# Kernel optimization log

Hardware: AMD Instinct MI355X
Metric: run time of the kernel (lower is better)

## Reference

```python
import math
import jax, jax.numpy as jnp
from jax import lax

D_MODEL = 1024
BATCH = 8
SEQ = 2048
DEPTH = 4

HD = 64
N_HEADS = D_MODEL // HD
N_KV = 4
Q_PER_KV = N_HEADS // N_KV
D_A = D_MODEL
D_B = N_HEADS * HD
D_C = D_MODEL
SGU_GROUPS = 8
CHUNK = 128
CONV_W = 3
CMP_LEN = 32
CMP_STRIDE = 16
CMP_HID = 2 * HD
SEL_BLOCK = 64
SEL_TOP_N = 8
WINDOW = 512
Q_BLOCK = 128
D_FF = 3 * D_MODEL
N_BUCKETS = 32
MAX_EXACT = N_BUCKETS // 2
REL_MAX_DIST = 128
N_IN = 3 * D_A + D_B + 6 * N_KV * HD + 3 * N_HEADS + 2 * D_C + 3 * D_MODEL
SCALE = HD ** -0.5
EPS = 1e-6
NEG_INF = -1e30
FORCE = 1e9


def rms_norm(x, g):
    x32 = x.astype(jnp.float32)
    y = x32 * lax.rsqrt(jnp.mean(x32 * x32, axis=-1, keepdims=True) + EPS)
    return (y * g.astype(jnp.float32)).astype(x.dtype)


def layer_norm(x, g, b):
    x32 = x.astype(jnp.float32)
    mu = jnp.mean(x32, axis=-1, keepdims=True)
    var = jnp.mean(jnp.square(x32 - mu), axis=-1, keepdims=True)
    y = (x32 - mu) * lax.rsqrt(var + EPS)
    return (y * g.astype(jnp.float32) + b.astype(jnp.float32)).astype(x.dtype)


def causal_dwconv3(x, w):
    s = x.shape[1]
    xp = jnp.pad(x, ((0, 0), (CONV_W - 1, 0), (0, 0)))
    return sum(w[k] * xp[:, k:k + s] for k in range(CONV_W))


def masked_softmax(logits, mask):
    lg = jnp.where(mask, logits, NEG_INF)
    return jnp.where(mask, jax.nn.softmax(lg, axis=-1), 0.0)


def rel_bucket(dist):
    dist = jnp.maximum(dist, 0)
    log_ratio = jnp.log(jnp.maximum(dist, 1).astype(jnp.float32) / MAX_EXACT) / math.log(REL_MAX_DIST / MAX_EXACT)
    large = MAX_EXACT + (log_ratio * (N_BUCKETS - MAX_EXACT)).astype(jnp.int32)
    return jnp.where(dist < MAX_EXACT, dist, jnp.minimum(large, N_BUCKETS - 1))


def compress_blocks(k, pos_emb, w1, w2):
    b_, g_, s_, _ = k.shape
    n_cmp = (s_ - CMP_LEN) // CMP_STRIDE + 1
    idx = CMP_STRIDE * jnp.arange(n_cmp)[:, None] + jnp.arange(CMP_LEN)[None]
    blocks = (k[:, :, idx] + pos_emb).reshape(b_, g_, n_cmp, CMP_LEN * HD)
    return jax.nn.gelu(blocks @ w1) @ w2


def nsa_mixer(q, kc, vc, ks, vs, kw, vw, gates, rel_bias, cmp_pos, cmp_w1, cmp_w2):
    b_, s_ = q.shape[0], q.shape[1]
    n_qb = s_ // Q_BLOCK
    q = q.reshape(b_, s_, N_KV, Q_PER_KV, HD).transpose(0, 2, 3, 1, 4)
    kc, vc, ks, vs, kw, vw = [a.transpose(0, 2, 1, 3) for a in (kc, vc, ks, vs, kw, vw)]
    k_cmp = compress_blocks(kc, cmp_pos[0], cmp_w1[0], cmp_w2[0])
    v_cmp = compress_blocks(vc, cmp_pos[1], cmp_w1[1], cmp_w2[1])
    n_cmp = k_cmp.shape[2]
    cmp_start = jnp.arange(n_cmp) * CMP_STRIDE
    cmp_end = cmp_start + CMP_LEN - 1
    n_blk = s_ // SEL_BLOCK
    n_sel = min(SEL_TOP_N, n_blk)
    blk_start = jnp.arange(n_blk) * SEL_BLOCK
    overlap = ((cmp_start[:, None] < blk_start[None] + SEL_BLOCK)
               & (cmp_end[:, None] >= blk_start[None])).astype(jnp.float32)
    k_blk = ks.reshape(b_, N_KV, n_blk, SEL_BLOCK, HD)
    v_blk = vs.reshape(b_, N_KV, n_blk, SEL_BLOCK, HD)
    kw_pad = jnp.pad(kw, ((0, 0), (0, 0), (WINDOW, 0), (0, 0)))
    vw_pad = jnp.pad(vw, ((0, 0), (0, 0), (WINDOW, 0), (0, 0)))
    table = rel_bias.astype(jnp.float32)
    table_g = table.reshape(N_BUCKETS, N_KV, Q_PER_KV).transpose(1, 0, 2)
    bi = jnp.arange(b_)[:, None, None, None]
    gi = jnp.arange(N_KV)[None, :, None, None]

    def static_bias(dist):
        return table[rel_bucket(dist)].reshape(dist.shape + (N_KV, Q_PER_KV)).transpose(2, 3, 0, 1)

    def block(args):
        qb, gb, i = args
        t0 = i * Q_BLOCK
        t = t0 + jnp.arange(Q_BLOCK)
        d_c = t[:, None] - cmp_end[None]
        ok_c = d_c >= 0
        lg = jnp.einsum('bgrqd,bgnd->bgrqn', qb, k_cmp).astype(jnp.float32) * SCALE + static_bias(d_c)
        p_c = masked_softmax(lg, ok_c)
        o_c = jnp.einsum('bgrqn,bgnd->bgrqd', p_c.astype(v_cmp.dtype), v_cmp)
        imp = jnp.einsum('bgrqn,nj->bgqj', p_c, overlap)
        cur = t // SEL_BLOCK
        j = jnp.arange(n_blk)
        forced = (j[None] == 0) | (j[None] == cur[:, None]) | (j[None] == cur[:, None] - 1)
        valid = blk_start[None] <= t[:, None]
        score = jnp.where(forced, FORCE, jnp.where(valid, imp, -FORCE))
        top_s, idx = lax.top_k(score, n_sel)
        n_key = n_sel * SEL_BLOCK
        k_g = k_blk[bi, gi, idx].reshape(b_, N_KV, Q_BLOCK, n_key, HD)
        v_g = v_blk[bi, gi, idx].reshape(b_, N_KV, Q_BLOCK, n_key, HD)
        pos = (idx[..., None] * SEL_BLOCK + jnp.arange(SEL_BLOCK)).reshape(b_, N_KV, Q_BLOCK, n_key)
        d_s = t[:, None] - pos
        ok_s = jnp.repeat(top_s >= 0, SEL_BLOCK, axis=-1) & (d_s >= 0)
        bias_s = jnp.moveaxis(table_g[gi, rel_bucket(d_s)], -1, 2)
        lg = jnp.einsum('bgrqd,bgqkd->bgrqk', qb, k_g).astype(jnp.float32) * SCALE + bias_s
        p_s = masked_softmax(lg, ok_s[:, :, None])
        o_s = jnp.einsum('bgrqk,bgqkd->bgrqd', p_s.astype(v_g.dtype), v_g)
        kwb = lax.dynamic_slice_in_dim(kw_pad, t0, WINDOW + Q_BLOCK, axis=2)
        vwb = lax.dynamic_slice_in_dim(vw_pad, t0, WINDOW + Q_BLOCK, axis=2)
        s_pos = t0 - WINDOW + jnp.arange(WINDOW + Q_BLOCK)
        d_w = t[:, None] - s_pos[None]
        ok_w = (d_w >= 0) & (d_w < WINDOW) & (s_pos[None] >= 0)
        lg = jnp.einsum('bgrqd,bgkd->bgrqk', qb, kwb).astype(jnp.float32) * SCALE + static_bias(d_w)
        p_w = masked_softmax(lg, ok_w)
        o_w = jnp.einsum('bgrqk,bgkd->bgrqd', p_w.astype(vwb.dtype), vwb)
        g = gb.reshape(b_, Q_BLOCK, 3, N_KV, Q_PER_KV).transpose(2, 0, 3, 4, 1)[..., None]
        return g[0] * o_c + g[1] * o_s + g[2] * o_w

    q_blocks = q.reshape(b_, N_KV, Q_PER_KV, n_qb, Q_BLOCK, HD).transpose(3, 0, 1, 2, 4, 5)
    g_blocks = gates.reshape(b_, n_qb, Q_BLOCK, 3, N_HEADS).transpose(1, 0, 2, 3, 4)
    out = lax.map(block, (q_blocks, g_blocks, jnp.arange(n_qb)))
    return out.transpose(1, 0, 4, 2, 3, 5).reshape(b_, s_, D_B)


def spatial_gating(u, v, w_s, b_s, g, bn):
    b_, s_, _ = v.shape
    v = layer_norm(v, g, bn).reshape(b_, s_ // CHUNK, CHUNK, SGU_GROUPS, D_C // SGU_GROUPS)
    w = jnp.where(jnp.tril(jnp.ones((CHUNK, CHUNK), dtype=bool)), w_s, 0)
    mixed = jnp.einsum('gts,bcsgk->bctgk', w, v) + b_s.T[:, :, None]
    return u * mixed.reshape(b_, s_, D_C)


def hybrid_mixer(h, rel_bias, w_in, conv_a, cmp_pos, cmp_w1, cmp_w2, sgu_w, sgu_b,
                 sgu_norm_g, sgu_norm_b, w_br_a, w_br_b, w_br_c, w_o):
    b_, s_, _ = h.shape
    proj = h @ w_in
    sizes = [D_A, D_A, D_A, D_B] + [N_KV * HD] * 6 + [3 * N_HEADS, D_C, D_C, D_MODEL, D_MODEL, D_MODEL]
    splits, acc = [], 0
    for sz in sizes[:-1]:
        acc += sz
        splits.append(acc)
    (gate_b, gate_c, val_a, q, kc, vc, ks, vs, kw, vw, g_nsa,
     u_c, v_c, g0, g1, g2) = jnp.split(proj, splits, axis=-1)
    out_a = gate_b * causal_dwconv3(gate_c * val_a, conv_a)
    kv = [a.reshape(b_, s_, N_KV, HD) for a in (kc, vc, ks, vs, kw, vw)]
    out_b = nsa_mixer(q.reshape(b_, s_, N_HEADS, HD), *kv,
                      jax.nn.sigmoid(g_nsa).reshape(b_, s_, 3, N_HEADS),
                      rel_bias, cmp_pos, cmp_w1, cmp_w2)
    out_c = spatial_gating(jax.nn.gelu(u_c), jax.nn.gelu(v_c), sgu_w, sgu_b, sgu_norm_g, sgu_norm_b)
    merged = (jax.nn.sigmoid(g0) * (out_a @ w_br_a)
              + jax.nn.sigmoid(g1) * (out_b @ w_br_b)
              + jax.nn.sigmoid(g2) * (out_c @ w_br_c))
    return merged @ w_o


def conv_ffn(h, w_up, conv_w, w_down):
    gate, val = jnp.split(h @ w_up, 2, axis=-1)
    return (jax.nn.gelu(causal_dwconv3(gate, conv_w)) * val) @ w_down


def setup_inputs(seed: int = 0) -> dict:
    key = jax.random.key(seed)
    ks = jax.random.split(key, 22)
    nrm = lambda k, shape, scale: scale * jax.random.normal(k, shape, jnp.float32)
    L = DEPTH
    return {
        'x': nrm(ks[0], (BATCH, SEQ, D_MODEL), 1.0),
        'rel_bias': nrm(ks[1], (N_BUCKETS, N_HEADS), 0.1),
        'norm_mix': 1.0 + nrm(ks[2], (L, D_MODEL), 0.01),
        'w_in': nrm(ks[3], (L, D_MODEL, N_IN), D_MODEL ** -0.5),
        'conv_a': nrm(ks[4], (L, CONV_W, D_A), CONV_W ** -0.5),
        'cmp_pos': nrm(ks[5], (L, 2, CMP_LEN, HD), 0.1),
        'cmp_w1': nrm(ks[6], (L, 2, CMP_LEN * HD, CMP_HID), (CMP_LEN * HD) ** -0.5),
        'cmp_w2': nrm(ks[7], (L, 2, CMP_HID, HD), CMP_HID ** -0.5),
        'sgu_w': nrm(ks[8], (L, SGU_GROUPS, CHUNK, CHUNK), CHUNK ** -0.5),
        'sgu_b': 1.0 + nrm(ks[9], (L, SGU_GROUPS, CHUNK), 0.01),
        'sgu_norm_g': 1.0 + nrm(ks[10], (L, D_C), 0.01),
        'sgu_norm_b': nrm(ks[11], (L, D_C), 0.01),
        'w_br_a': nrm(ks[12], (L, D_A, D_MODEL), D_A ** -0.5),
        'w_br_b': nrm(ks[13], (L, D_B, D_MODEL), D_B ** -0.5),
        'w_br_c': nrm(ks[14], (L, D_C, D_MODEL), D_C ** -0.5),
        'w_o': nrm(ks[15], (L, D_MODEL, D_MODEL), D_MODEL ** -0.5),
        'norm_ffn': 1.0 + nrm(ks[16], (L, D_MODEL), 0.01),
        'ffn_w_up': nrm(ks[17], (L, D_MODEL, 2 * D_FF), D_MODEL ** -0.5),
        'ffn_conv': nrm(ks[18], (L, CONV_W, D_FF), CONV_W ** -0.5),
        'ffn_w_down': nrm(ks[19], (L, D_FF, D_MODEL), D_FF ** -0.5),
        'norm_final': 1.0 + nrm(ks[20], (D_MODEL,), 0.01),
    }


def reference(x, rel_bias, norm_mix, w_in, conv_a, cmp_pos, cmp_w1, cmp_w2, sgu_w, sgu_b,
              sgu_norm_g, sgu_norm_b, w_br_a, w_br_b, w_br_c, w_o, norm_ffn, ffn_w_up,
              ffn_conv, ffn_w_down, norm_final):
    for l in range(DEPTH):
        h = rms_norm(x, norm_mix[l])
        x = x + hybrid_mixer(h, rel_bias, w_in[l], conv_a[l], cmp_pos[l], cmp_w1[l], cmp_w2[l],
                             sgu_w[l], sgu_b[l], sgu_norm_g[l], sgu_norm_b[l],
                             w_br_a[l], w_br_b[l], w_br_c[l], w_o[l])
        h = rms_norm(x, norm_ffn[l])
        x = x + conv_ffn(h, ffn_w_up[l], ffn_conv[l], ffn_w_down[l])
    return rms_norm(x, norm_final)
```

## Files before the change

kernel.hip:

```cpp
#include <hip/hip_runtime.h>
#include <hip/hip_cooperative_groups.h>
#include <cstdio>
namespace cg = cooperative_groups;

#ifndef PHASE_MASK
#define PHASE_MASK 0x1fff
#endif
#define PHON(k) ((PHASE_MASK >> (k)) & 1)
#ifndef PER_PHASE_LAUNCH
#define PER_PHASE_LAUNCH 0
#endif

#define LAS __attribute__((address_space(3)))
#define DEV __device__ __forceinline__
#define OPQV(x) asm volatile("" : "+v"(x))
#define OPQS(x) asm volatile("" : "+s"(x))
typedef unsigned short bf16_t;
typedef short bf16x8 __attribute__((ext_vector_type(8)));
typedef float f32x4 __attribute__((ext_vector_type(4)));
typedef unsigned u32x4 __attribute__((ext_vector_type(4)));
typedef unsigned u32x2 __attribute__((ext_vector_type(2)));

constexpr int T_ = 16384, S_ = 2048, NP = 11008, NIN = 10800, DFF = 3072;
constexpr int COL_GB = 0, COL_GC = 1024, COL_VA = 2048, COL_Q = 3072, COL_KC = 4096, COL_VC = 4352, COL_KS = 4608, COL_VS = 4864,
// ... 231 lines not shown
        for (int i = 0; i < 8; ++i) { float y[8];
#pragma unroll
            for (int c = 0; c < 8; ++c) {
                const float g0 = acc[i >> 2][0][i & 3][c >> 2][c & 3];
                const float gm1 = i >= 1 ? acc[(i - 1 < 0 ? 0 : i - 1) >> 2][0][(i - 1 < 0 ? 0 : i - 1) & 3][c >> 2][c & 3] : p7[c];
                const float gm2 = i >= 2 ? acc[(i - 2 < 0 ? 0 : i - 2) >> 2][0][(i - 2 < 0 ? 0 : i - 2) & 3][c >> 2][c & 3] : (i == 0 ? p6[c] : p7[c]);
                y[c] = gelu_t(w[0][c] * gm2 + w[1][c] * gm1 + w[2][c] * g0) * acc[i >> 2][1][i & 3][c >> 2][c & 3]; }
            if (!(halo && i < 2)) *(u32x4*)(outp + (size_t)i * DFF) = pack8(y); }
        return true;
    }
};

template <class Epi, class Sched>
DEV void gemm_phase(LAS unsigned char* lds, const Gemm g, const Sched& S, const Epi& E) {
    int tid = threadIdx.x; OPQV(tid);
    const int wid = __builtin_amdgcn_readfirstlane(tid >> 6), lane = tid & 63, wr = wid >> 2, wc = wid & 3, fr = lane & 15, fq = lane >> 4;
    const int K = g.K, nt = K / BK;
    unsigned voffA[2], voffB[2];
#pragma unroll
    for (int i = 0; i < 2; ++i) { int R, C; stage_rc(tid * 16 + i * 8192, R, C); const int Rb = Epi::PERM ? ((R & ~31) + perm32(R & 31)) : R;
        const int Ra = Epi::ROWPERM ? (((R >> 6) * 16 + (R & 15)) * 8 + ((R >> 4) & 3)) : R;
        voffA[i] = (unsigned)(Ra * K + C) * 2u; voffB[i] = (unsigned)(Rb * K + C) * 2u; }
    const size_t kstep = (size_t)(BK * 2);
    const size_t hstep = (size_t)HALF * K * 2;
    const size_t hstepA = Epi::ROWPERM ? (size_t)4 * K * 2 : hstep;
    const size_t tstep = 2 * hstep;
    const unsigned ldsw = (unsigned)wid * 1024u;
    const int aoff = lds_byte(wr * 64 + fr, fq * 8), boff = lds_byte(wc * 32 + fr, fq * 8);
#define PG8_SA(b, h) (((b) * 2 + (h)) * HTB)
#define PG8_SB(b, h) ((4 + (b) * 2 + (h)) * HTB)
#define PG8_STAGE(bufoff, gbase, voff) do { _Pragma("unroll") for (int _i = 0; _i < 2; ++_i) \
        __builtin_amdgcn_global_load_lds((const unsigned*)((const char*)(gbase) + (voff)[_i]), (LAS unsigned*)(lds + (bufoff) + ldsw + _i * 8192), 16, 0, 0); } while (0)
#define PG8_LDA(dst, b, h) do { _Pragma("unroll") for (int m = 0; m < 4; ++m) _Pragma("unroll") for (int k = 0; k < 2; ++k) dst[m][k] = *(const LAS bf16x8*)(lds + PG8_SA(b, h) + aoff + m * 2048 + k * 1024); } while (0)
#define PG8_LDB(dst, b, h) do { _Pragma("unroll") for (int n = 0; n < 2; ++n) _Pragma("unroll") for (int k = 0; k < 2; ++k) dst[n][k] = *(const LAS bf16x8*)(lds + PG8_SB(b, h) + boff + n * 2048 + k * 1024); } while (0)
#define PG8_MMA(ai, bj, At, Bt) do { __builtin_amdgcn_s_setprio(1); _Pragma("unroll") for (int m = 0; m < 4; ++m) _Pragma("unroll") for (int n = 0; n < 2; ++n) _Pragma("unroll") for (int k = 0; k < 2; ++k) \
        acc[ai][bj][m][n] = __builtin_amdgcn_mfma_f32_16x16x32_bf16(Bt[n][k], At[m][k], acc[ai][bj][m][n], 0, 0, 0); __builtin_amdgcn_s_setprio(0); } while (0)
#define PG8_WAIT_V(n) asm volatile("s_waitcnt vmcnt(" #n ")" ::: "memory")
#define PG8_WAIT_L(n) asm volatile("s_waitcnt lgkmcnt(" #n ")" ::: "memory")
#define PG8_BAR __builtin_amdgcn_s_barrier()
#define PG8_SCHED __builtin_amdgcn_sched_barrier(0)
    Unit cur, nxt; int ui = 0;
    if (!S.next(0, cur)) return;
    f32x4 acc[2][2][4][2];
#pragma unroll
    for (int a = 0; a < 2; ++a)
#pragma unroll
        for (int b = 0; b < 2; ++b)
#pragma unroll
            for (int m = 0; m < 4; ++m)
#pragma unroll
                for (int n = 0; n < 2; ++n) acc[a][b][m][n] = (f32x4){0.f, 0.f, 0.f, 0.f};
    bf16x8 At[4][2], B0[2][2], B1[2][2];
    const char* cA = (const char*)g.A + (size_t)cur.pm * tstep; const char* cB = (const char*)g.Bt + (size_t)cur.pn * tstep;
    PG8_STAGE(PG8_SB(0, 0), cB, voffB); PG8_STAGE(PG8_SA(0, 0), cA, voffA); PG8_STAGE(PG8_SB(0, 1), cB + hstep, voffB); PG8_STAGE(PG8_SA(0, 1), cA + hstepA, voffA);
    if (wr == 1) PG8_BAR;
    PG8_WAIT_V(4); PG8_BAR;
    PG8_STAGE(PG8_SB(1, 0), cB + kstep, voffB); PG8_STAGE(PG8_SA(1, 0), cA + kstep, voffA); PG8_STAGE(PG8_SB(1, 1), cB + hstep + kstep, voffB);
    PG8_WAIT_V(6); PG8_BAR;
    for (;;) {
        const bool has_next = S.next(ui + 1, nxt);
        const char* nA = has_next ? (const char*)g.A + (size_t)nxt.pm * tstep : cA; const char* nB = has_next ? (const char*)g.Bt + (size_t)nxt.pn * tstep : cB;
        for (int t = 0; t < nt; t += 2) {
            const bool last = (t == nt - 2);
            const char* a1 = cA + (size_t)(t + 1) * kstep;
            const char* a2 = last ? nA : cA + (size_t)(t + 2) * kstep; const char* b2 = last ? nB : cB + (size_t)(t + 2) * kstep;
            const char* a3 = a2 + kstep; const char* b3 = b2 + kstep;
            PG8_LDB(B0, 0, 0); PG8_SCHED; PG8_LDA(At, 0, 0); PG8_STAGE(PG8_SA(1, 1), a1 + hstepA, voffA);
            PG8_WAIT_L(8); PG8_BAR; PG8_WAIT_L(0); PG8_MMA(0, 0, At, B0); PG8_BAR; PG8_SCHED;
            PG8_LDB(B1, 0, 1); PG8_STAGE(PG8_SB(0, 0), b2, voffB);
            PG8_BAR; PG8_WAIT_L(0); PG8_MMA(0, 1, At, B1); PG8_BAR;
            PG8_LDA(At, 0, 1); PG8_STAGE(PG8_SA(0, 0), a2, voffA);
            PG8_BAR; PG8_WAIT_L(0); PG8_MMA(1, 0, At, B0); PG8_BAR; PG8_SCHED;
            PG8_STAGE(PG8_SB(0, 1), b2 + hstep, voffB);
            PG8_WAIT_V(6); PG8_BAR; PG8_MMA(1, 1, At, B1); PG8_BAR;
            PG8_LDB(B0, 1, 0); PG8_SCHED; PG8_LDA(At, 1, 0); PG8_STAGE(PG8_SA(0, 1), a2 + hstepA, voffA);
            PG8_WAIT_L(8); PG8_BAR; PG8_WAIT_L(0); PG8_MMA(0, 0, At, B0); PG8_BAR; PG8_SCHED;
            PG8_LDB(B1, 1, 1); PG8_STAGE(PG8_SB(1, 0), b3, voffB);
            PG8_BAR; PG8_WAIT_L(0); PG8_MMA(0, 1, At, B1); PG8_BAR;
            PG8_LDA(At, 1, 1); PG8_STAGE(PG8_SA(1, 0), a3, voffA);
            PG8_BAR; PG8_WAIT_L(0); PG8_MMA(1, 0, At, B0); PG8_BAR; PG8_SCHED;
            PG8_STAGE(PG8_SB(1, 1), b3 + hstep, voffB);
            PG8_WAIT_V(6); PG8_BAR; PG8_MMA(1, 1, At, B1); PG8_BAR;
        }
        const bool rst = E(acc, cur, wr, wc, fr, fq);
        if (!has_next) break;
        if (rst) {
#pragma unroll
        for (int a = 0; a < 2; ++a)
#pragma unroll
            for (int b = 0; b < 2; ++b)
#pragma unroll
                for (int m = 0; m < 4; ++m)
#pragma unroll
                    for (int n = 0; n < 2; ++n) acc[a][b][m][n] = (f32x4){0.f, 0.f, 0.f, 0.f}; }
        cur = nxt; cA = nA; cB = nB; ++ui;
    }
    PG8_WAIT_V(0);
    if (wr == 0) PG8_BAR;
    PG8_BAR;
#undef PG8_SA
#undef PG8_SB
#undef PG8_STAGE
#undef PG8_LDA
#undef PG8_LDB
#undef PG8_MMA
#undef PG8_WAIT_V
#undef PG8_WAIT_L
#undef PG8_BAR
#undef PG8_SCHED
}
}

DEV int map_col(int n, int Nsrc, int mode) {
    if (mode == 1) { if (n < 4096) { const int U = n >> 8, c = n & 255; const int fq = (c >> 3) & 3; const int t = (c >> 7) * 2 + ((c >> 2) & 1), ch = 64 * U + ((c >> 5) & 3) * 16 + (fq & 1) * 8 + (fq >> 1) * 4 + (c & 3); return t * 1024 + ch; }
        if (n < 5632) return n;
        if (n < 6656) return 6704 + (n - 5632);
        if (n < 10752) { const int m = n - 6656, U = m >> 8, c = m & 255;
            const int fq = (c >> 3) & 3; const int t = (c >> 7) * 2 + ((c >> 2) & 1), ch = 64 * U + ((c >> 5) & 3) * 16 + (fq & 1) * 8 + (fq >> 1) * 4 + (c & 3);
            return (t == 0 ? 7728 : t == 1 ? 8752 : t == 2 ? 9776 : 5680) + ch; }
        if (n < 10800) return n - 5120; return -1; }
    if (mode == 2) { const int pn = n >> 8, r = n & 255; return r < 128 ? 128 * pn + r : 3072 + 128 * pn + (r - 128); }
    return n < Nsrc ? n : -1;
}
DEV void lds_barrier() { asm volatile("s_waitcnt lgkmcnt(0)" ::: "memory"); __builtin_amdgcn_s_barrier(); asm volatile("" ::: "memory"); }
template <int NW>
DEV void convT(LAS unsigned char* lds, const float* src, int K, int Nsrc, bf16_t* dst, int Npad, int mode, int rot) {
    LAS float* tile = (LAS float*)lds;
    int tid = threadIdx.x; OPQV(tid); const int G = gridDim.x;
    constexpr int PW = NW + 1, NL = NW * 64 / 512, RPI = 512 / NW, TPN = 512 / NW, KS = 64 / TPN;
    const int ntk = K / 64, ntn = Npad / NW, ntiles = ntk * ntn;
    const int n = tid % NW, kr = tid / NW;
    int tix = (blockIdx.x + G - (rot % G)) % G;
    float ld[NL];
    if (tix < ntiles) { const int n0 = (tix / ntk) * NW, k0 = (tix % ntk) * 64; const int sc = map_col(n0 + n, Nsrc, mode);
#pragma unroll
// ... 223 lines not shown
#pragma unroll
    for (int n = 0; n < 8; ++n) acc[n] = (f32x4){0.f, 0.f, 0.f, 0.f};
#pragma unroll
    for (int ks = 0; ks < 4; ++ks) { const int s0 = ks * 32 + g4 * 8;
        float wf[8] = {wa[ks][0], wa[ks][1], wa[ks][2], wa[ks][3], wb[ks][0], wb[ks][1], wb[ks][2], wb[ks][3]};
#pragma unroll
        for (int j = 0; j < 8; ++j) if (s0 + j > t) wf[j] = 0.f;
        const bf16x8 wfr = as_bf16x8(pack8(wf));
#pragma unroll
        for (int n = 0; n < 8; ++n) { const bf16x8 vf = *(const LAS bf16x8*)(lds + ((n * 16 + fr) * 136 + s0) * 2);
            acc[n] = __builtin_amdgcn_mfma_f32_16x16x32_bf16(vf, wfr, acc[n], 0, 0, 0); } }
#pragma unroll
    for (int n = 0; n < 8; ++n) { const int c = g * 128 + n * 16 + g4 * 4;
        u32x2 w; w.x = cvt_pk_bf16(bflo(uu[n].x) * (acc[n][0] + bias), bfhi(uu[n].x) * (acc[n][1] + bias)); w.y = cvt_pk_bf16(bflo(uu[n].y) * (acc[n][2] + bias), bfhi(uu[n].y) * (acc[n][3] + bias));
        *(u32x2*)(OC + tok * 1024 + c) = w; }
    __syncthreads();
}
DEV void phase_actfix(const float* GL, const float* GF, const float* cw, bf16_t* ACT, int pm0, int npm) {
    int tid = threadIdx.x; OPQV(tid);
    for (int idx = tid; idx < npm * 768; idx += 512) {
        const int pm = pm0 + idx / 768, r = idx % 768, t = r / 384, c = (r - t * 384) * 8;
        const bool first = (pm & 7) == 0;
        const float* gf = GF + ((size_t)(pm * 2 + t) * 2) * DFF + c;
        const float* gl = GL + (size_t)(first ? 0 : pm - 1) * 2 * DFF + c;
        const float* gm1p = t == 0 ? gl + DFF : GF + ((size_t)(pm * 2) * 2) * DFF + c;
        const float* gm2p = t == 0 ? gl : gl + DFF;
        float y[8];
#pragma unroll
        for (int hf = 0; hf < 2; ++hf) { const f32x4 g0 = *(const f32x4*)(gf + hf * 4), vv = *(const f32x4*)(gf + DFF + hf * 4);
            f32x4 gm1 = *(const f32x4*)(gm1p + hf * 4), gm2 = *(const f32x4*)(gm2p + hf * 4);
            if (first) { gm2 = (f32x4){0.f, 0.f, 0.f, 0.f}; if (t == 0) gm1 = gm2; }
            const f32x4 w0 = *(const f32x4*)(cw + c + hf * 4), w1 = *(const f32x4*)(cw + DFF + c + hf * 4), w2 = *(const f32x4*)(cw + 2 * DFF + c + hf * 4);
#pragma unroll
            for (int j = 0; j < 4; ++j) y[hf * 4 + j] = gelu_t(w0[j] * gm2[j] + w1[j] * gm1[j] + w2[j] * g0[j]) * vv[j]; }
        *(u32x4*)(ACT + ((size_t)pm * 256 + t) * DFF + c) = pack8(y);
    }
}

constexpr int AT_KS = 0, AT_VT = 18432, AT_BT = 36864, AT_BK = 38944, AT_IMP = 39936, AT_MASK = 72704, AT_IMPF = 72960, AT_RB = 81152, AT_NEXT = 83200;

struct KVRegs { u32x4 k, v; };
DEV KVRegs kv_fetch(const bf16_t* kbase, const bf16_t* vbase, int tid) {
    KVRegs r;
    r.k = *(const u32x4*)(kbase + tid * 8); r.v = *(const u32x4*)(vbase + (tid & 63) * 64 + (tid >> 6) * 8); return r;
}
DEV void kv_store(LAS unsigned char* lds, const KVRegs& r, int buf, int tid) {
    const int key = tid >> 3, c8 = (tid & 7) * 8;
    unsigned kw = AT_KS + buf * 9216 + (key * 72 + c8) * 2, vw = AT_VT + buf * 9216 + ((tid >> 6) * 8 * 72 + (tid & 63)) * 2; OPQV(kw); OPQV(vw);
    *(LAS u32x4*)(lds + kw) = r.k;
#pragma unroll
    for (int j = 0; j < 4; ++j) { *(LAS bf16_t*)(lds + vw + j * 288) = (bf16_t)(r.v[j] & 0xffffu); *(LAS bf16_t*)(lds + vw + j * 288 + 144) = (bf16_t)(r.v[j] >> 16); }
}

DEV void attn_tile(LAS unsigned char* lds, const bf16x8 (&qf)[2][2], int tl, int kpos0, int mode, bool near, bool wedge, bool rowsel, const float (&cbias)[2],
                   unsigned kb, unsigned vb_, unsigned btb, int g4, float (&mrun)[2], float (&lrun)[2], f32x4 (&O)[2][4]) {
    f32x4 sc[2][4];
    float ci[2];
#pragma unroll
    for (int hh = 0; hh < 2; ++hh) { const float mne = mrun[hh] < -1e29f ? 0.f : mrun[hh];
        ci[hh] = (mode == 1 && !rowsel) ? NEG_ : ((near && !wedge) ? -mne : cbias[hh] - mne); }
    {
        bf16x8 kf[4][2];
#pragma unroll
        for (int kt = 0; kt < 4; ++kt) { kf[kt][0] = *(const LAS bf16x8*)(lds + kb + kt * 2304); kf[kt][1] = *(const LAS bf16x8*)(lds + kb + kt * 2304 + 64); }
        __builtin_amdgcn_sched_barrier(0);
#pragma unroll
        for (int kt = 0; kt < 4; ++kt)
#pragma unroll
            for (int hh = 0; hh < 2; ++hh) sc[hh][kt] = __builtin_amdgcn_mfma_f32_16x16x32_bf16(kf[kt][0], qf[hh][0], (f32x4){ci[hh], ci[hh], ci[hh], ci[hh]}, 0, 0, 0);
#pragma unroll
        for (int kt = 0; kt < 4; ++kt)
#pragma unroll
            for (int hh = 0; hh < 2; ++hh) sc[hh][kt] = __builtin_amdgcn_mfma_f32_16x16x32_bf16(kf[kt][1], qf[hh][1], sc[hh][kt], 0, 0, 0);
    }
    if (wedge) {
#pragma unroll
        for (int kt = 0; kt < 4; ++kt)
#pragma unroll
            for (int r = 0; r < 4; ++r) { const bool valid = tl - (kpos0 + kt * 16 + g4 * 4 + r) < 512;
#pragma unroll
                for (int hh = 0; hh < 2; ++hh) sc[hh][kt][r] = valid ? sc[hh][kt][r] : NEG_; }
    } else if (near) {
#pragma unroll
        for (int kt = 0; kt < 4; ++kt)
#pragma unroll
            for (int r = 0; r < 4; ++r) { const int dist = tl - (kpos0 + kt * 16 + g4 * 4 + r);
                const int idx = (dist < -1 ? -1 : (dist > 128 ? 128 : dist)) + 1;
#pragma unroll
                for (int hh = 0; hh < 2; ++hh) sc[hh][kt][r] = sc[hh][kt][r] + *(const LAS float*)(lds + btb + idx * 4 + hh * 520); }
    }
    bf16x8 pf[2][2];
#pragma unroll
    for (int hh = 0; hh < 2; ++hh) {
        float lm = fmaxf(fmaxf(sc[hh][0][0], sc[hh][0][1]), fmaxf(sc[hh][0][2], sc[hh][0][3]));
#pragma unroll
        for (int kt = 1; kt < 4; ++kt) lm = fmaxf(lm, fmaxf(fmaxf(sc[hh][kt][0], sc[hh][kt][1]), fmaxf(sc[hh][kt][2], sc[hh][kt][3])));
        const bool inval = mrun[hh] < -1e29f;
        if (__any(lm > (inval ? -1e29f : 20.f))) {
            float mx = fmaxf(lm, __shfl_xor(lm, 16)); mx = fmaxf(mx, __shfl_xor(mx, 32));
            float d = 0.f, alpha = 1.f;
            if (mx > -1e29f) { d = inval ? mx : fmaxf(mx, 0.f); alpha = inval ? 1.f : __builtin_amdgcn_exp2f(-d); mrun[hh] = inval ? mx : mrun[hh] + d; }
#pragma unroll
            for (int kt = 0; kt < 4; ++kt) sc[hh][kt] = sc[hh][kt] - d;
            lrun[hh] *= alpha;
#pragma unroll
            for (int dt = 0; dt < 4; ++dt) O[hh][dt] = O[hh][dt] * alpha;
        }
        float rs = 0.f;
#pragma unroll
        for (int kt = 0; kt < 4; ++kt)
#pragma unroll
            for (int r = 0; r < 4; ++r) { const float p = __builtin_amdgcn_exp2f(sc[hh][kt][r]); sc[hh][kt][r] = p; rs += p; }
        lrun[hh] += rs;
#pragma unroll
        for (int kc = 0; kc < 2; ++kc) { u32x4 w; w.x = cvt_pk_bf16(sc[hh][2 * kc][0], sc[hh][2 * kc][1]); w.y = cvt_pk_bf16(sc[hh][2 * kc][2], sc[hh][2 * kc][3]);
            w.z = cvt_pk_bf16(sc[hh][2 * kc + 1][0], sc[hh][2 * kc + 1][1]); w.w = cvt_pk_bf16(sc[hh][2 * kc + 1][2], sc[hh][2 * kc + 1][3]); pf[hh][kc] = as_bf16x8(w); }
    }
#pragma unroll
    for (int dt = 0; dt < 4; ++dt)
#pragma unroll
        for (int kc = 0; kc < 2; ++kc) {
            const u32x2 va = *(const LAS u32x2*)(lds + vb_ + dt * 2304 + kc * 64);
            const u32x2 vb = *(const LAS u32x2*)(lds + vb_ + dt * 2304 + kc * 64 + 32);
            const bf16x8 vf = as_bf16x8((u32x4){va.x, va.y, vb.x, vb.y});
#pragma unroll
            for (int hh = 0; hh < 2; ++hh) O[hh][dt] = __builtin_amdgcn_mfma_f32_16x16x32_bf16(vf, pf[hh][kc], O[hh][dt], 0, 0, 0);
        }
}

DEV void attn_item(LAS unsigned char* lds, const bf16_t* P, const bf16_t* QB, const bf16_t* KV, const bf16_t* KC, const bf16_t* VC, const float* rel_bias, bf16_t* OB, int b, int g, int qt) {
    int tid = threadIdx.x; OPQV(tid);
    const int lane = tid & 63, wave = tid >> 6, fr = lane & 15, g4 = lane >> 4;
    const int qs = wave >> 1, hp = wave & 1;
    const int tl = qt * 64 + qs * 16 + fr;
    const size_t tok = (size_t)b * S_ + tl;
    unsigned kb = AT_KS + (fr * 72 + g4 * 8) * 2, vb1 = AT_VT + (fr * 72 + g4 * 4) * 2, vb2 = AT_VT + (fr * 136 + g4 * 4) * 2, btb = AT_BT + hp * 1040;
    OPQV(kb); OPQV(vb1); OPQV(vb2); OPQV(btb);
    LAS float* BT = (LAS float*)(lds + AT_BT);
    const LAS int* BK = (const LAS int*)(lds + AT_BK);
    LAS float* IA = (LAS float*)(lds + AT_IMP);
    LAS float* IB = (LAS float*)(lds + AT_IMP + 16384);
    LAS unsigned* MASK = (LAS unsigned*)(lds + AT_MASK);

    bf16x8 qf[2][2];
#pragma unroll
    for (int hh = 0; hh < 2; ++hh)
#pragma unroll
        for (int ks = 0; ks < 2; ++ks) { float qv[8]; unpack8(*(const u32x4*)(QB + tok * 1024 + (g * 4 + hp * 2 + hh) * 64 + ks * 32 + g4 * 8), qv);
#pragma unroll
            for (int e = 0; e < 8; ++e) qv[e] *= QSC_;
            qf[hh][ks] = as_bf16x8(pack8(qv)); }
    float gate[3][2];
#pragma unroll
    for (int br = 0; br < 3; ++br)
#pragma unroll
        for (int hh = 0; hh < 2; ++hh) gate[br][hh] = bf2f(P[tok * NP + COL_GN + br * 16 + g * 4 + hp * 2 + hh]);
    f32x4 F[2][4];
#pragma unroll
    for (int hh = 0; hh < 2; ++hh)
#pragma unroll
        for (int dt = 0; dt < 4; ++dt) F[hh][dt] = (f32x4){0.f, 0.f, 0.f, 0.f};

    const bf16_t* pbg = KV + (size_t)(b * 4 + g) * S_ * 64;
    KVRegs pre = kv_fetch(pbg + 2 * KV_TENSOR, pbg + 3 * KV_TENSOR, tid);
    {
        const bf16_t* kc = KC + (size_t)(b * 4 + g) * 128 * 64; const bf16_t* vc = VC + (size_t)(b * 4 + g) * 128 * 64;
#pragma unroll
        for (int it = 0; it < 2; ++it) { const int idx = it * 512 + tid, key = idx >> 3, c8 = (idx & 7) * 8;
            const u32x4 kv = *(const u32x4*)(kc + key * 64 + c8); const u32x4 vv = *(const u32x4*)(vc + key * 64 + c8);
            unsigned kw = AT_KS + (key * 72 + c8) * 2, vw = AT_VT + (c8 * 136 + key) * 2; OPQV(kw); OPQV(vw);
            *(LAS u32x4*)(lds + kw) = kv;
#pragma unroll
            for (int j = 0; j < 4; ++j) { *(LAS bf16_t*)(lds + vw + j * 544) = (bf16_t)(vv[j] & 0xffffu); *(LAS bf16_t*)(lds + vw + j * 544 + 272) = (bf16_t)(vv[j] >> 16); } }
        for (int e = tid; e < 4 * 130; e += 512) { const int r = e / 130, k = e - r * 130; BT[e] = k == 0 ? NEG_ : LOG2E_ * *(const LAS float*)(lds + AT_RB + (BK[k - 1] * 16 + g * 4 + r) * 4); }
    }
    __syncthreads();
    {
        const int nkt = min(8, (4 * qt + 2) / 16 + 1);
        float ia[8], ib[8];
#pragma unroll
        for (int kt = 0; kt < 8; ++kt) { ia[kt] = 0.f; ib[kt] = 0.f; }
#pragma unroll
        for (int hh = 0; hh < 2; ++hh) {
            f32x4 sc[8];
#pragma unroll
            for (int kt = 0; kt < 8; ++kt) {
                if (kt < nkt) {
                    const bf16x8 k0 = *(const LAS bf16x8*)(lds + kb + kt * 2304);
                    const bf16x8 k1 = *(const LAS bf16x8*)(lds + kb + kt * 2304 + 64);
                    f32x4 a = (f32x4){0.f, 0.f, 0.f, 0.f};
                    a = __builtin_amdgcn_mfma_f32_16x16x32_bf16(k0, qf[hh][0], a, 0, 0, 0);
                    a = __builtin_amdgcn_mfma_f32_16x16x32_bf16(k1, qf[hh][1], a, 0, 0, 0);
#pragma unroll
                    for (int r = 0; r < 4; ++r) { const int n = kt * 16 + g4 * 4 + r; const int dist = tl - (16 * n + 31);
                        const int idx = (dist < -1 ? -1 : (dist > 128 ? 128 : dist)) + 1;
                        a[r] = a[r] + *(const LAS float*)(lds + btb + idx * 4 + hh * 520); }
                    sc[kt] = a;
                } else sc[kt] = (f32x4){NEG_, NEG_, NEG_, NEG_};
            }
            float mx = NEG_;
#pragma unroll
            for (int kt = 0; kt < 8; ++kt)
#pragma unroll
                for (int r = 0; r < 4; ++r) mx = fmaxf(mx, sc[kt][r]);
            mx = fmaxf(mx, __shfl_xor(mx, 16)); mx = fmaxf(mx, __shfl_xor(mx, 32));
            float rs = 0.f;
#pragma unroll
            for (int kt = 0; kt < 8; ++kt)
#pragma unroll
                for (int r = 0; r < 4; ++r) { const float s = sc[kt][r]; const float p = s > -1e29f ? __builtin_amdgcn_exp2f(s - mx) : 0.f; sc[kt][r] = p; rs += p; }
            rs += __shfl_xor(rs, 16); rs += __shfl_xor(rs, 32);
            const float inv = rs > 0.f ? 1.f / rs : 0.f;
#pragma unroll
            for (int kt = 0; kt < 8; ++kt) { sc[kt] = sc[kt] * inv; ia[kt] += (sc[kt][0] + sc[kt][1]) + (sc[kt][2] + sc[kt][3]); ib[kt] += sc[kt][3]; }
            f32x4 Oc[4];
#pragma unroll
            for (int dt = 0; dt < 4; ++dt) Oc[dt] = (f32x4){0.f, 0.f, 0.f, 0.f};
#pragma unroll
            for (int kc = 0; kc < 4; ++kc) {
                if (2 * kc < nkt) {
                    u32x4 w; w.x = cvt_pk_bf16(sc[2 * kc][0], sc[2 * kc][1]); w.y = cvt_pk_bf16(sc[2 * kc][2], sc[2 * kc][3]);
                    w.z = cvt_pk_bf16(sc[2 * kc + 1][0], sc[2 * kc + 1][1]); w.w = cvt_pk_bf16(sc[2 * kc + 1][2], sc[2 * kc + 1][3]);
                    const bf16x8 pf = as_bf16x8(w);
#pragma unroll
                    for (int dt = 0; dt < 4; ++dt) {
                        const u32x2 va = *(const LAS u32x2*)(lds + vb2 + dt * 4352 + kc * 64);
                        const u32x2 vb = *(const LAS u32x2*)(lds + vb2 + dt * 4352 + kc * 64 + 32);
                        const bf16x8 vf = as_bf16x8((u32x4){va.x, va.y, vb.x, vb.y});
                        Oc[dt] = __builtin_amdgcn_mfma_f32_16x16x32_bf16(vf, pf, Oc[dt], 0, 0, 0);
                    }
                }
            }
#pragma unroll
            for (int dt = 0; dt < 4; ++dt) F[hh][dt] = F[hh][dt] + Oc[dt] * gate[0][hh];
            __builtin_amdgcn_sched_barrier(0);
        }
        unsigned iw = AT_IMP + ((hp * 64 + qs * 16 + fr) * 32 + g4) * 4; OPQV(iw);
#pragma unroll
        for (int kt = 0; kt < 8; ++kt) { *(LAS float*)(lds + iw + kt * 16) = ia[kt]; *(LAS float*)(lds + iw + kt * 16 + 16384) = ib[kt]; }
    }
    __syncthreads();
    {
        LAS float* IMPF = (LAS float*)(lds + AT_IMPF);
#pragma unroll
        for (int it = 0; it < 4; ++it) { const int e = it * 512 + tid, q = e >> 5, j = e & 31;
            float v = IA[q * 32 + j] + IA[(64 + q) * 32 + j]; if (j > 0) v += IB[q * 32 + j - 1] + IB[(64 + q) * 32 + j - 1];
            IMPF[e] = v; }
        __syncthreads();
        const int cur = qt;
        const unsigned forced = 1u | (1u << cur) | (cur > 0 ? (1u << (cur - 1)) : 0u);
        const int need = 8 - __popc(forced);
        for (int it = 0; it < 4; ++it) { const int q = wave * 8 + it * 2 + (lane >> 5), j = lane & 31;
            const float v = IMPF[q * 32 + j]; int rank = 0;
            for (int jp = 1; jp <= cur - 2; ++jp) { const float vp = IMPF[q * 32 + jp]; rank += (vp > v || (vp == v && jp < j)) ? 1 : 0; }
            const bool sel = (j >= 1) && (j <= cur - 2) && (rank < need);
            const unsigned long long bal = __ballot(sel);
            const unsigned mq = forced | (unsigned)(lane < 32 ? bal : (bal >> 32));
            if (j == 0) MASK[q] = mq; }
    }
    __syncthreads();
    const unsigned mymask = MASK[qs * 16 + fr];
    unsigned anym = MASK[lane];
#pragma unroll
    for (int o = 32; o >= 1; o >>= 1) anym |= __shfl_xor(anym, o);
    anym = __builtin_amdgcn_readfirstlane(anym);
    {
        float cbias[2]; cbias[0] = *(const LAS float*)(lds + btb + 516); cbias[1] = *(const LAS float*)(lds + btb + 516 + 520);
        float mrun[2] = {NEG_, NEG_}, lrun[2] = {0.f, 0.f}; f32x4 O[2][4];
#pragma unroll
        for (int hh = 0; hh < 2; ++hh)
#pragma unroll
            for (int dt = 0; dt < 4; ++dt) O[hh][dt] = (f32x4){0.f, 0.f, 0.f, 0.f};
        unsigned rem = anym & (qt >= 31 ? 0xffffffffu : ((2u << qt) - 1u)); rem &= ~1u;
        int mode = 1, j = 0, buf = 0;
        for (;;) {
            kv_store(lds, pre, buf, tid);
            __syncthreads();
            int mode_n = mode, j_n = 0; bool more = true;
            if (mode == 1) { if (rem != 0u) { j_n = __builtin_ctz(rem); rem &= rem - 1u; } else { mode_n = 2; j_n = max(0, qt - 8); } }
            else { j_n = j + 1; more = j_n <= qt; }
            if (more) { const bf16_t* base = pbg + (size_t)j_n * 64 * 64 + (mode_n == 1 ? 2 : 4) * KV_TENSOR; pre = kv_fetch(base, base + KV_TENSOR, tid); }
            const bool near = (j >= qt - 2), wedge = (mode == 2 && j == qt - 8 && j < qt - 2);
            attn_tile(lds, qf, tl, j * 64, mode, near, wedge, ((mymask >> j) & 1u) != 0u, cbias, kb + buf * 9216, vb1 + buf * 9216, btb, g4, mrun, lrun, O);
            if (mode_n != mode || !more) {
#pragma unroll
                for (int hh = 0; hh < 2; ++hh) { float lt = lrun[hh]; lt += __shfl_xor(lt, 16); lt += __shfl_xor(lt, 32); const float sc = lt > 0.f ? gate[mode][hh] / lt : 0.f;
#pragma unroll
                    for (int dt = 0; dt < 4; ++dt) { F[hh][dt] = F[hh][dt] + O[hh][dt] * sc; O[hh][dt] = (f32x4){0.f, 0.f, 0.f, 0.f}; }
                    mrun[hh] = NEG_; lrun[hh] = 0.f; }
            }
            if (!more) break;
            mode = mode_n; j = j_n; buf ^= 1;
        }
    }
#pragma unroll
    for (int hh = 0; hh < 2; ++hh)
#pragma unroll
        for (int dt = 0; dt < 4; ++dt) { u32x2 w; w.x = cvt_pk_bf16(F[hh][dt][0], F[hh][dt][1]); w.y = cvt_pk_bf16(F[hh][dt][2], F[hh][dt][3]);
            *(u32x2*)(OB + tok * 1024 + (g * 4 + hp * 2 + hh) * 64 + dt * 16 + g4 * 4) = w; }
}

DEV void phase_mix(LAS unsigned char* lds, const bf16_t* P, const bf16_t* QB, const bf16_t* KV, const bf16_t* KC, const bf16_t* VC, const float* rel_bias, bf16_t* OB,
                   const bf16_t* VN, const float* sgu_w, const float* sgu_b, bf16_t* OC, int* ctr) {
    int tid = threadIdx.x; OPQV(tid);
    LAS int* BK = (LAS int*)(lds + AT_BK);
    if (tid < 129) { int bk; if (tid < 16) bk = tid; else { const float lr = log2f((float)tid * (1.f / 16.f)) * (1.f / 3.f); bk = 16 + (int)(lr * 16.f); if (bk > 31) bk = 31; } BK[tid] = bk; }
    *(LAS float*)(lds + AT_RB + tid * 4) = rel_bias[tid];
    __syncthreads();
    for (;;) {
        if (tid == 0) *(LAS int*)(lds + AT_NEXT) = atomicAdd(ctr, 1);
        __syncthreads();
        const int i = *(const LAS int*)(lds + AT_NEXT);
        __syncthreads();
        if (i >= 2048) break;
        if (i < 1024) attn_item(lds, P, QB, KV, KC, VC, rel_bias, OB, (i & 31) >> 2, i & 3, 31 - (i >> 5));
        else sgu_item(lds, P, VN, sgu_w, sgu_b, OC, i - 1024);
        __syncthreads();
    }
}


#define XB_TMO      128
#define XB_XCNT(j)  (256  + 64 * (j))
#define XB_XSUB(j)  (1280 + 64 * (j))
#define XB_XGEN(j)  (2304 + 64 * (j))
#define XB_TOP      3328
#define XB_TOPGEN   3392
#define XCD_BAR_WORDS 3456
#define XB_SPIN_CAP (1u << 20)
DEV unsigned xb_ld(unsigned* p)              { return __hip_atomic_load(p, __ATOMIC_RELAXED, __HIP_MEMORY_SCOPE_AGENT); }
DEV unsigned xb_add(unsigned* p, unsigned v) { return __hip_atomic_fetch_add(p, v, __ATOMIC_RELAXED, __HIP_MEMORY_SCOPE_AGENT); }
DEV unsigned xb_xcc_id() { return (unsigned)__builtin_amdgcn_s_getreg((3 << 11) | 20) & 0xFu; }
#define XB_SPIN(cond, bar) do { unsigned _sp = 0; while (cond) { __builtin_amdgcn_s_sleep(1); \
    if ((++_sp & 255u) == 0u) { if (xb_ld(&(bar)[XB_TMO])) break; if (_sp > XB_SPIN_CAP) { atomicAdd(&(bar)[XB_TMO], 1u); break; } } } } while (0)
struct XcdBarrier { unsigned* bar; unsigned x; volatile LAS unsigned* st; };
DEV XcdBarrier xcd_barrier_post(unsigned* bar, volatile LAS unsigned* st) {
// ... 146 lines not shown
```

Baseline: 5.000 ms.

## Coarsen GEMM pipeline barriers and fold attention masking into bias table lookup

The persistent GEMM main loop now loads both B fragments together and issues two MFMA groups per barrier phase, halving the barrier count per k-step and reordering global staging loads. Separately, the attention bias table drops its sentinel NEG entry; masking for causal, window-edge and selection is applied explicitly with a validity predicate, and the wedge path merges into the near path. This cuts sync overhead in GEMM but changes vmcnt wait depths, which risks stalls or hazards. The table offsets change to match.

```diff
diff --git a/kernel.hip b/kernel.hip
--- a/kernel.hip
+++ b/kernel.hip
@@ -307,9 +307,9 @@
                 for (int n = 0; n < 2; ++n) acc[a][b][m][n] = (f32x4){0.f, 0.f, 0.f, 0.f};
     bf16x8 At[4][2], B0[2][2], B1[2][2];
     const char* cA = (const char*)g.A + (size_t)cur.pm * tstep; const char* cB = (const char*)g.Bt + (size_t)cur.pn * tstep;
-    PG8_STAGE(PG8_SB(0, 0), cB, voffB); PG8_STAGE(PG8_SA(0, 0), cA, voffA); PG8_STAGE(PG8_SB(0, 1), cB + hstep, voffB); PG8_STAGE(PG8_SA(0, 1), cA + hstepA, voffA);
+    PG8_STAGE(PG8_SB(0, 0), cB, voffB); PG8_STAGE(PG8_SB(0, 1), cB + hstep, voffB); PG8_STAGE(PG8_SA(0, 0), cA, voffA); PG8_STAGE(PG8_SA(0, 1), cA + hstepA, voffA);
     if (wr == 1) PG8_BAR;
-    PG8_WAIT_V(4); PG8_BAR;
+    PG8_WAIT_V(2); PG8_BAR;
     PG8_STAGE(PG8_SB(1, 0), cB + kstep, voffB); PG8_STAGE(PG8_SA(1, 0), cA + kstep, voffA); PG8_STAGE(PG8_SB(1, 1), cB + hstep + kstep, voffB);
     PG8_WAIT_V(6); PG8_BAR;
     for (;;) {
@@ -320,22 +320,14 @@
             const char* a1 = cA + (size_t)(t + 1) * kstep;
             const char* a2 = last ? nA : cA + (size_t)(t + 2) * kstep; const char* b2 = last ? nB : cB + (size_t)(t + 2) * kstep;
             const char* a3 = a2 + kstep; const char* b3 = b2 + kstep;
-            PG8_LDB(B0, 0, 0); PG8_SCHED; PG8_LDA(At, 0, 0); PG8_STAGE(PG8_SA(1, 1), a1 + hstepA, voffA);
-            PG8_WAIT_L(8); PG8_BAR; PG8_WAIT_L(0); PG8_MMA(0, 0, At, B0); PG8_BAR; PG8_SCHED;
-            PG8_LDB(B1, 0, 1); PG8_STAGE(PG8_SB(0, 0), b2, voffB);
-            PG8_BAR; PG8_WAIT_L(0); PG8_MMA(0, 1, At, B1); PG8_BAR;
-            PG8_LDA(At, 0, 1); PG8_STAGE(PG8_SA(0, 0), a2, voffA);
-            PG8_BAR; PG8_WAIT_L(0); PG8_MMA(1, 0, At, B0); PG8_BAR; PG8_SCHED;
-            PG8_STAGE(PG8_SB(0, 1), b2 + hstep, voffB);
-            PG8_WAIT_V(6); PG8_BAR; PG8_MMA(1, 1, At, B1); PG8_BAR;
-            PG8_LDB(B0, 1, 0); PG8_SCHED; PG8_LDA(At, 1, 0); PG8_STAGE(PG8_SA(0, 1), a2 + hstepA, voffA);
-            PG8_WAIT_L(8); PG8_BAR; PG8_WAIT_L(0); PG8_MMA(0, 0, At, B0); PG8_BAR; PG8_SCHED;
-            PG8_LDB(B1, 1, 1); PG8_STAGE(PG8_SB(1, 0), b3, voffB);
-            PG8_BAR; PG8_WAIT_L(0); PG8_MMA(0, 1, At, B1); PG8_BAR;
-            PG8_LDA(At, 1, 1); PG8_STAGE(PG8_SA(1, 0), a3, voffA);
-            PG8_BAR; PG8_WAIT_L(0); PG8_MMA(1, 0, At, B0); PG8_BAR; PG8_SCHED;
-            PG8_STAGE(PG8_SB(1, 1), b3 + hstep, voffB);
-            PG8_WAIT_V(6); PG8_BAR; PG8_MMA(1, 1, At, B1); PG8_BAR;
+            PG8_LDB(B0, 0, 0); PG8_LDB(B1, 0, 1); PG8_SCHED; PG8_LDA(At, 0, 0); PG8_STAGE(PG8_SA(1, 1), a1 + hstepA, voffA);
+            PG8_WAIT_V(8); PG8_WAIT_L(0); PG8_BAR; PG8_MMA(0, 0, At, B0); PG8_MMA(0, 1, At, B1); PG8_BAR; PG8_SCHED;
+            PG8_LDA(At, 0, 1); PG8_STAGE(PG8_SB(0, 0), b2, voffB); PG8_STAGE(PG8_SB(0, 1), b2 + hstep, voffB); PG8_STAGE(PG8_SA(0, 0), a2, voffA);
+            PG8_WAIT_V(8); PG8_WAIT_L(0); PG8_BAR; PG8_MMA(1, 0, At, B0); PG8_MMA(1, 1, At, B1); PG8_BAR; PG8_SCHED;
+            PG8_LDB(B0, 1, 0); PG8_LDB(B1, 1, 1); PG8_SCHED; PG8_LDA(At, 1, 0); PG8_STAGE(PG8_SA(0, 1), a2 + hstepA, voffA);
+            PG8_WAIT_V(8); PG8_WAIT_L(0); PG8_BAR; PG8_MMA(0, 0, At, B0); PG8_MMA(0, 1, At, B1); PG8_BAR; PG8_SCHED;
+            PG8_LDA(At, 1, 1); PG8_STAGE(PG8_SB(1, 0), b3, voffB); PG8_STAGE(PG8_SB(1, 1), b3 + hstep, voffB); PG8_STAGE(PG8_SA(1, 0), a3, voffA);
+            PG8_WAIT_V(8); PG8_WAIT_L(0); PG8_BAR; PG8_MMA(1, 0, At, B0); PG8_MMA(1, 1, At, B1); PG8_BAR; PG8_SCHED;
         }
         const bool rst = E(acc, cur, wr, wc, fr, fq);
         if (!has_next) break;
@@ -665,13 +657,13 @@
     for (int j = 0; j < 4; ++j) { *(LAS bf16_t*)(lds + vw + j * 288) = (bf16_t)(r.v[j] & 0xffffu); *(LAS bf16_t*)(lds + vw + j * 288 + 144) = (bf16_t)(r.v[j] >> 16); }
 }
 
-DEV void attn_tile(LAS unsigned char* lds, const bf16x8 (&qf)[2][2], int tl, int kpos0, int mode, bool near, bool wedge, bool rowsel, const float (&cbias)[2],
+DEV void attn_tile(LAS unsigned char* lds, const bf16x8 (&qf)[2][2], int tl, int kpos0, int mode, bool near, bool rowsel, const float (&cbias)[2],
                    unsigned kb, unsigned vb_, unsigned btb, int g4, float (&mrun)[2], float (&lrun)[2], f32x4 (&O)[2][4]) {
     f32x4 sc[2][4];
     float ci[2];
 #pragma unroll
     for (int hh = 0; hh < 2; ++hh) { const float mne = mrun[hh] < -1e29f ? 0.f : mrun[hh];
-        ci[hh] = (mode == 1 && !rowsel) ? NEG_ : ((near && !wedge) ? -mne : cbias[hh] - mne); }
+        ci[hh] = near ? -mne : (((mode == 1 && !rowsel) ? NEG_ : cbias[hh]) - mne); }
     {
         bf16x8 kf[4][2];
 #pragma unroll
@@ -686,21 +678,15 @@
 #pragma unroll
             for (int hh = 0; hh < 2; ++hh) sc[hh][kt] = __builtin_amdgcn_mfma_f32_16x16x32_bf16(kf[kt][1], qf[hh][1], sc[hh][kt], 0, 0, 0);
     }
-    if (wedge) {
+    if (near) {
 #pragma unroll
         for (int kt = 0; kt < 4; ++kt)
 #pragma unroll
-            for (int r = 0; r < 4; ++r) { const bool valid = tl - (kpos0 + kt * 16 + g4 * 4 + r) < 512;
-#pragma unroll
-                for (int hh = 0; hh < 2; ++hh) sc[hh][kt][r] = valid ? sc[hh][kt][r] : NEG_; }
-    } else if (near) {
-#pragma unroll
-        for (int kt = 0; kt < 4; ++kt)
-#pragma unroll
             for (int r = 0; r < 4; ++r) { const int dist = tl - (kpos0 + kt * 16 + g4 * 4 + r);
-                const int idx = (dist < -1 ? -1 : (dist > 128 ? 128 : dist)) + 1;
-#pragma unroll
-                for (int hh = 0; hh < 2; ++hh) sc[hh][kt][r] = sc[hh][kt][r] + *(const LAS float*)(lds + btb + idx * 4 + hh * 520); }
+                const bool valid = dist >= 0 && (mode == 1 ? rowsel : dist < 512);
+                const int idx = dist < 0 ? 0 : (dist > 128 ? 128 : dist);
+#pragma unroll
+                for (int hh = 0; hh < 2; ++hh) { const float s = sc[hh][kt][r] + *(const LAS float*)(lds + btb + idx * 4 + hh * 516); sc[hh][kt][r] = valid ? s : NEG_; } }
     }
     bf16x8 pf[2][2];
 #pragma unroll
@@ -747,7 +733,7 @@
     const int qs = wave >> 1, hp = wave & 1;
     const int tl = qt * 64 + qs * 16 + fr;
     const size_t tok = (size_t)b * S_ + tl;
-    unsigned kb = AT_KS + (fr * 72 + g4 * 8) * 2, vb1 = AT_VT + (fr * 72 + g4 * 4) * 2, vb2 = AT_VT + (fr * 136 + g4 * 4) * 2, btb = AT_BT + hp * 1040;
+    unsigned kb = AT_KS + (fr * 72 + g4 * 8) * 2, vb1 = AT_VT + (fr * 72 + g4 * 4) * 2, vb2 = AT_VT + (fr * 136 + g4 * 4) * 2, btb = AT_BT + hp * 1032;
     OPQV(kb); OPQV(vb1); OPQV(vb2); OPQV(btb);
     LAS float* BT = (LAS float*)(lds + AT_BT);
     const LAS int* BK = (const LAS int*)(lds + AT_BK);
@@ -785,7 +771,7 @@
             *(LAS u32x4*)(lds + kw) = kv;
 #pragma unroll
             for (int j = 0; j < 4; ++j) { *(LAS bf16_t*)(lds + vw + j * 544) = (bf16_t)(vv[j] & 0xffffu); *(LAS bf16_t*)(lds + vw + j * 544 + 272) = (bf16_t)(vv[j] >> 16); } }
-        for (int e = tid; e < 4 * 130; e += 512) { const int r = e / 130, k = e - r * 130; BT[e] = k == 0 ? NEG_ : LOG2E_ * *(const LAS float*)(lds + AT_RB + (BK[k - 1] * 16 + g * 4 + r) * 4); }
+        for (int e = tid; e < 4 * 129; e += 512) { const int r = e / 129, idx = e - r * 129; BT[e] = LOG2E_ * *(const LAS float*)(lds + AT_RB + (BK[idx] * 16 + g * 4 + r) * 4); }
     }
     __syncthreads();
     {
@@ -806,8 +792,9 @@
                     a = __builtin_amdgcn_mfma_f32_16x16x32_bf16(k1, qf[hh][1], a, 0, 0, 0);
 #pragma unroll
                     for (int r = 0; r < 4; ++r) { const int n = kt * 16 + g4 * 4 + r; const int dist = tl - (16 * n + 31);
-                        const int idx = (dist < -1 ? -1 : (dist > 128 ? 128 : dist)) + 1;
-                        a[r] = a[r] + *(const LAS float*)(lds + btb + idx * 4 + hh * 520); }
+                        const int idx = dist < 0 ? 0 : (dist > 128 ? 128 : dist);
+                        const float s = a[r] + *(const LAS float*)(lds + btb + idx * 4 + hh * 516);
+                        a[r] = dist >= 0 ? s : NEG_; }
                     sc[kt] = a;
                 } else sc[kt] = (f32x4){NEG_, NEG_, NEG_, NEG_};
             }
@@ -878,7 +865,7 @@
     for (int o = 32; o >= 1; o >>= 1) anym |= __shfl_xor(anym, o);
     anym = __builtin_amdgcn_readfirstlane(anym);
     {
-        float cbias[2]; cbias[0] = *(const LAS float*)(lds + btb + 516); cbias[1] = *(const LAS float*)(lds + btb + 516 + 520);
+        float cbias[2]; cbias[0] = *(const LAS float*)(lds + btb + 512); cbias[1] = *(const LAS float*)(lds + btb + 512 + 516);
         float mrun[2] = {NEG_, NEG_}, lrun[2] = {0.f, 0.f}; f32x4 O[2][4];
 #pragma unroll
         for (int hh = 0; hh < 2; ++hh)
@@ -893,8 +880,8 @@
             if (mode == 1) { if (rem != 0u) { j_n = __builtin_ctz(rem); rem &= rem - 1u; } else { mode_n = 2; j_n = max(0, qt - 8); } }
             else { j_n = j + 1; more = j_n <= qt; }
             if (more) { const bf16_t* base = pbg + (size_t)j_n * 64 * 64 + (mode_n == 1 ? 2 : 4) * KV_TENSOR; pre = kv_fetch(base, base + KV_TENSOR, tid); }
-            const bool near = (j >= qt - 2), wedge = (mode == 2 && j == qt - 8 && j < qt - 2);
-            attn_tile(lds, qf, tl, j * 64, mode, near, wedge, ((mymask >> j) & 1u) != 0u, cbias, kb + buf * 9216, vb1 + buf * 9216, btb, g4, mrun, lrun, O);
+            const bool near = (j >= qt - 2) || (mode == 2 && j == qt - 8);
+            attn_tile(lds, qf, tl, j * 64, mode, near, ((mymask >> j) & 1u) != 0u, cbias, kb + buf * 9216, vb1 + buf * 9216, btb, g4, mrun, lrun, O);
             if (mode_n != mode || !more) {
 #pragma unroll
                 for (int hh = 0; hh < 2; ++hh) { float lt = lrun[hh]; lt += __shfl_xor(lt, 16); lt += __shfl_xor(lt, 32); const float sc = lt > 0.f ? gate[mode][hh] / lt : 0.f;
```

New measurement: 4.885 ms. 2.3% less time.
